# Kernel tuning notes

Hardware: AMD Instinct MI355X
Metric: run time of the kernel (lower is better)

The kernel has to match this reference:

```python
import jax, jax.numpy as jnp
from jax import lax
import numpy as np

D_MODEL = 1024
BATCH = 8
SEQ = 2048
DEPTH = 2
DEC_BATCH = 128
DEC_SEQ = 8

N_META = 16
EPS = 1e-6
D_FF = 2816
N_BRANCH = 4
BRANCH_WIDTH = 256

DN_HEADS = 4
DN_DK = 64
DN_DV = 64
DN_QK = DN_HEADS * DN_DK
DN_VW = DN_HEADS * DN_DV
DN_CONV = 4
DN_CHUNK = 64

S5_WIDTH = 256
S5_GROUP = 16
S5_GROUPS = S5_WIDTH // S5_GROUP
S5_STATE = 64

LRU_WIDTH = 256
LRU_BLOCKS = 4
LRU_BLOCK = LRU_WIDTH // LRU_BLOCKS
LRU_CONV = 4
LRU_C = 8.0

CV_WIDTH = 256
CV_KERNEL = 31

IN_SIZES = (DN_QK, DN_QK, DN_VW, DN_VW, DN_HEADS, DN_HEADS, S5_WIDTH, LRU_WIDTH, LRU_WIDTH, CV_WIDTH, CV_WIDTH, N_BRANCH * D_MODEL)
N_IN = 2 * DN_QK + 2 * DN_VW + 2 * DN_HEADS + S5_WIDTH + 2 * LRU_WIDTH + 2 * CV_WIDTH + N_BRANCH * D_MODEL


def rmsnorm(x, g):
    xf = x.astype(jnp.float32)
    y = xf * lax.rsqrt(jnp.mean(xf * xf, axis=-1, keepdims=True) + EPS)
    return (y * g.astype(jnp.float32)).astype(x.dtype)


def layernorm(x, g, b):
    xf = x.astype(jnp.float32)
    xc = xf - jnp.mean(xf, axis=-1, keepdims=True)
    y = xc * lax.rsqrt(jnp.mean(xc * xc, axis=-1, keepdims=True) + EPS)
    return (y * g.astype(jnp.float32) + b.astype(jnp.float32)).astype(x.dtype)


def l2norm(x):
    return x * lax.rsqrt(jnp.sum(x * x, axis=-1, keepdims=True) + EPS)


def swiglu(x, w_gu, w_down):
    gate, up = jnp.split(x @ w_gu, 2, axis=-1)
    return (jax.nn.silu(gate) * up) @ w_down


def causal_dwconv(buf, x, w):
    k_width, ch = w.shape
    xf = jnp.concatenate([buf.astype(x.dtype), x], axis=1)
    y = lax.conv_general_dilated(xf, w[:, None, :].astype(x.dtype), window_strides=(1,), padding='VALID',
                                 dimension_numbers=('NWC', 'WIO', 'NWC'), feature_group_count=ch)
    return y, xf[:, xf.shape[1] - (k_width - 1):]


def linear_scan(a, b):
    def combine(e1, e2):
        a1, b1 = e1
        a2, b2 = e2
        return a1 * a2, a2 * b1 + b2
    return lax.associative_scan(combine, (a, b), axis=1)[1]


def to_chunks(a, n, c):
    bsz, _, h = a.shape[:3]
    a = a.reshape(bsz, n, c, h, *a.shape[3:])
    return jnp.moveaxis(jnp.moveaxis(a, 1, 0), 3, 2)


def gated_delta_rule(q, k, v, g, beta, s0):
    bsz, t, h, dk = q.shape
    dv = v.shape[-1]
    c = min(DN_CHUNK, t)
    pad = (-t) % c
    n = (t + pad) // c

    def lpad(a):
        return jnp.pad(a, [(0, 0), (pad, 0)] + [(0, 0)] * (a.ndim - 2))

    qc = to_chunks(lpad(q * dk ** -0.5), n, c)
    kc = to_chunks(lpad(k), n, c)
    vc = to_chunks(lpad(v), n, c)
    bc = to_chunks(lpad(beta), n, c)
    gc = jnp.cumsum(to_chunks(lpad(g), n, c), axis=-1)
    causal = jnp.tril(jnp.ones((c, c), bool))
    strict = jnp.tril(jnp.ones((c, c), bool), -1)
    diff = gc[..., :, None] - gc[..., None, :]
    decay = jnp.where(causal, jnp.exp(jnp.where(causal, diff, 0.0)), 0.0)
    kb = kc * bc[..., None]
    lower = jnp.where(strict, jnp.einsum('nbhid,nbhjd->nbhij', kb, kc) * decay, 0.0)
    rhs = jnp.concatenate([vc * bc[..., None], kb * jnp.exp(gc)[..., None]], axis=-1)
    sol = lax.linalg.triangular_solve(lower + jnp.eye(c, dtype=q.dtype), rhs, left_side=True, lower=True)
    u_c, w_c = sol[..., :dv], sol[..., dv:]
    intra = jnp.where(causal, jnp.einsum('nbhid,nbhjd->nbhij', qc, kc) * decay, 0.0)

    def step(s, inp):
        qi, ki, ui, wi, ai, gi = inp
        v_new = ui - jnp.einsum('bhck,bhkv->bhcv', wi, s)
        o = (jnp.einsum('bhck,bhkv->bhcv', qi * jnp.exp(gi)[..., None], s)
             + jnp.einsum('bhij,bhjv->bhiv', ai, v_new))
        g_last = gi[..., -1]
        k_dec = ki * jnp.exp(g_last[..., None] - gi)[..., None]
        s = s * jnp.exp(g_last)[..., None, None] + jnp.einsum('bhck,bhcv->bhkv', k_dec, v_new)
        return s, o

    s_fin, o = lax.scan(step, s0, (qc, kc, u_c, w_c, intra, gc))
    o = jnp.moveaxis(jnp.moveaxis(o, 2, 3), 0, 1).reshape(bsz, n * c, h, dv)[:, pad:]
    return o, s_fin


def delta_branch(q_in, k_in, v_in, z, b_in, a_in, conv_buf, s0, conv_w, a_log, dt_bias, norm_g):
    bsz, t, _ = q_in.shape
    f32 = jnp.float32
    qkv, new_buf = causal_dwconv(conv_buf, jnp.concatenate([q_in, k_in, v_in], axis=-1), conv_w)
    qkv = jax.nn.silu(qkv.astype(f32))
    q, k, v = jnp.split(qkv, [DN_QK, 2 * DN_QK], axis=-1)
    q = l2norm(q.reshape(bsz, t, DN_HEADS, DN_DK))
    k = l2norm(k.reshape(bsz, t, DN_HEADS, DN_DK))
    v = v.reshape(bsz, t, DN_HEADS, DN_DV)
    beta = jax.nn.sigmoid(b_in.astype(f32))
    g = -jnp.exp(a_log.astype(f32)) * jax.nn.softplus(a_in.astype(f32) + dt_bias.astype(f32))
    o, s_new = gated_delta_rule(q, k, v, g, beta, s0.astype(f32))
    o = o * lax.rsqrt(jnp.mean(o * o, axis=-1, keepdims=True) + EPS) * norm_g.astype(f32)
    o = o * jax.nn.silu(z.astype(f32).reshape(bsz, t, DN_HEADS, DN_DV))
    return o.reshape(bsz, t, DN_VW).astype(q_in.dtype), new_buf, s_new.astype(s0.dtype)


def s5_branch(u, h0_re, h0_im, lam_re, lam_im, log_step, b_re, b_im, c_re, c_im, d_skip, w_glu, b_glu):
    bsz, t, _ = u.shape
    f32 = jnp.float32
    uf = u.astype(f32).reshape(bsz, t, S5_GROUPS, S5_GROUP)
    lam_re = lam_re.astype(f32)
    lam_im = lam_im.astype(f32)
    dt = jnp.exp(log_step.astype(f32))[:, None]
    mag = jnp.exp(lam_re * dt)
    lb_re = mag * jnp.cos(lam_im * dt)
    lb_im = mag * jnp.sin(lam_im * dt)
    den = lam_re * lam_re + lam_im * lam_im
    cf_re = ((lb_re - 1.0) * lam_re + lb_im * lam_im) / den
    cf_im = (lb_im * lam_re - (lb_re - 1.0) * lam_im) / den
    bu_re = jnp.einsum('btgc,gpc->btgp', uf, b_re.astype(f32))
    bu_im = jnp.einsum('btgc,gpc->btgp', uf, b_im.astype(f32))
    x_re = cf_re * bu_re - cf_im * bu_im
    x_im = cf_re * bu_im + cf_im * bu_re
    h0r = h0_re.astype(f32)
    h0i = h0_im.astype(f32)
    x_re = x_re.at[:, 0].add(lb_re * h0r - lb_im * h0i)
    x_im = x_im.at[:, 0].add(lb_re * h0i + lb_im * h0r)
    a_re = jnp.broadcast_to(lb_re, x_re.shape)
    a_im = jnp.broadcast_to(lb_im, x_im.shape)

    def combine(e1, e2):
        a1r, a1i, b1r, b1i = e1
        a2r, a2i, b2r, b2i = e2
        return (a1r * a2r - a1i * a2i, a1r * a2i + a1i * a2r,
                a2r * b1r - a2i * b1i + b2r, a2r * b1i + a2i * b1r + b2i)

    _, _, h_re, h_im = lax.associative_scan(combine, (a_re, a_im, x_re, x_im), axis=1)
    y = (jnp.einsum('btgp,gcp->btgc', h_re, c_re.astype(f32)) - jnp.einsum('btgp,gcp->btgc', h_im, c_im.astype(f32))
         + d_skip.astype(f32).reshape(S5_GROUPS, S5_GROUP) * uf)
    y = jax.nn.gelu(y.reshape(bsz, t, S5_WIDTH))
    ga, gb = jnp.split(y @ w_glu.astype(f32) + b_glu.astype(f32), 2, axis=-1)
    out = ga * jax.nn.sigmoid(gb)
    return out.astype(u.dtype), h_re[:, -1].astype(h0_re.dtype), h_im[:, -1].astype(h0_im.dtype)


def lru_branch(x_in, gate_in, conv_buf, h0, conv_w, conv_b, w_a, b_a, w_x, b_x, lam):
    bsz, t, _ = x_in.shape
    f32 = jnp.float32
    xc, new_buf = causal_dwconv(conv_buf, x_in, conv_w)
    xf = xc.astype(f32) + conv_b.astype(f32)
    xb = xf.reshape(bsz, t, LRU_BLOCKS, LRU_BLOCK)
    r = jax.nn.sigmoid(jnp.einsum('btnc,ncd->btnd', xb, w_a.astype(f32)).reshape(bsz, t, LRU_WIDTH) + b_a.astype(f32))
    i = jax.nn.sigmoid(jnp.einsum('btnc,ncd->btnd', xb, w_x.astype(f32)).reshape(bsz, t, LRU_WIDTH) + b_x.astype(f32))
    log_a = -LRU_C * r * jax.nn.softplus(-lam.astype(f32))
    a = jnp.exp(log_a)
    b = jnp.sqrt(-jnp.expm1(2.0 * log_a)) * (i * xf)
    b = b.at[:, 0].add(a[:, 0] * h0.astype(f32))
    h = linear_scan(a, b)
    out = h * jax.nn.gelu(gate_in.astype(f32))
    return out.astype(x_in.dtype), new_buf, h[:, -1].astype(h0.dtype)


def conv_branch(val, gate, conv_buf, conv_w, conv_b, ln_g, ln_b):
    glu = val * jax.nn.sigmoid(gate)
    y, new_buf = causal_dwconv(conv_buf, glu, conv_w)
    y = layernorm(y + conv_b.astype(y.dtype), ln_g, ln_b)
    return jax.nn.silu(y), new_buf


def decoder_layer(x, st, p):
    s_dn, s_dnc, s_re, s_im, s_lru, s_lruc, s_cv = st
    x = x + 0.5 * swiglu(rmsnorm(x, p['ffn1_norm']), p['ffn1_w_gu'], p['ffn1_w_down'])
    u = rmsnorm(x, p['mix_norm'])
    z = u @ p['w_in']
    dq, dk, dv, dz, db, da, su, lx, lg, cval, cgate, zg = jnp.split(z, np.cumsum(IN_SIZES)[:-1].tolist(), axis=-1)
    oa, n_dnc, n_dn = delta_branch(dq, dk, dv, dz, db, da, s_dnc, s_dn, p['dn_conv_w'], p['dn_a_log'],
                                   p['dn_dt_bias'], p['dn_norm'])
    ob, n_re, n_im = s5_branch(su, s_re, s_im, p['s5_lam_re'], p['s5_lam_im'], p['s5_log_step'], p['s5_b_re'],
                               p['s5_b_im'], p['s5_c_re'], p['s5_c_im'], p['s5_d'], p['s5_w_glu'], p['s5_b_glu'])
    oc, n_lruc, n_lru = lru_branch(lx, lg, s_lruc, s_lru, p['lru_conv_w'], p['lru_conv_b'], p['lru_w_a'],
                                   p['lru_b_a'], p['lru_w_x'], p['lru_b_x'], p['lru_lam'])
    od, n_cv = conv_branch(cval, cgate, s_cv, p['cv_conv_w'], p['cv_conv_b'], p['cv_ln_g'], p['cv_ln_b'])
    branches = jnp.stack([oa, ob, oc, od], axis=-2)
    proj = jnp.einsum('btnc,ncd->btnd', branches, p['w_branch'])
    gates = jax.nn.sigmoid(zg.reshape(*zg.shape[:-1], N_BRANCH, D_MODEL))
    x = x + jnp.sum(gates * proj, axis=-2) @ p['w_out']
    x = x + 0.5 * swiglu(rmsnorm(x, p['ffn2_norm']), p['ffn2_w_gu'], p['ffn2_w_down'])
    return x, (n_dn, n_dnc, n_re, n_im, n_lru, n_lruc, n_cv)
# ... rest of the reference not shown
```

## Files before the change

kernel.hip:

```cpp
#include <hip/hip_runtime.h>
#include <hip/hip_bf16.h>
#include <hip/hip_cooperative_groups.h>
#include <cstdio>
namespace cg = cooperative_groups;

typedef unsigned short u16;
using bf16x8 = __attribute__((ext_vector_type(8))) short;
using f32x4 = __attribute__((ext_vector_type(4))) float;
using u32x4 = __attribute__((ext_vector_type(4))) unsigned int;
#define DEV __device__ __forceinline__

struct P { const float* in[46]; float* out; char* ws; };

constexpr int NTOK = 17536, TP = 2064, NPR = 16512, ZW = 2304, MT = 137;
constexpr size_t OFF_X = 65536;
constexpr size_t OFF_W = OFF_X + (size_t)NTOK * 1024 * 4;
constexpr size_t W_GU1 = 0, W_DN1 = 5767168, W_INM = 8650752, W_ING = 11010048, W_BR = 15204352, W_OUT = 16252928,
                 W_GLU = 17301504, W_GU2 = 17432576, W_DN2 = 23199744, W_END = 26083328;
constexpr size_t OFF_XN = OFF_W + W_END * 2;
constexpr size_t OFF_BA = OFF_XN + (size_t)NTOK * 1024 * 2;
constexpr size_t OFF_D = OFF_BA + (size_t)NTOK * 8 * 4;
constexpr size_t D_H = 0, D_ZM = 0, D_M = 0, D_BR = 80805888, D_LA = 116719616, D_LB = 125698048, D_Y5 = 134676480;
constexpr size_t WS_NEED = OFF_D + 143654912;
constexpr size_t OFF_GAMMA = 1024;
// ... 317 lines not shown
        for (int mi = 0; mi < 4; ++mi)
#pragma unroll
          for (int ni = 0; ni < 4; ++ni)
            acc[mi][nh * 4 + ni] = __builtin_amdgcn_mfma_f32_16x16x32_bf16(a[mi], b[ni], acc[mi][nh * 4 + ni], 0, 0, 0);
      }
    }
  }
}
DEV void dual_tile256(const u16* A, const u16* Wt, int mt, int nt, u16* out, u16* sA, u16* sB) {
  f32x4 acc[4][8];
#pragma unroll
  for (int i = 0; i < 4; ++i)
#pragma unroll
    for (int j = 0; j < 8; ++j) acc[i][j] = (f32x4){0.f, 0.f, 0.f, 0.f};
  gemm_acc256(A + (size_t)mt * 128 * 1024, 1024, Wt + (size_t)nt * 256 * 1024, 1024, 1024, acc, sA, sB);
  const int tid0 = tid_(); const int lane = tid0 & 63, w = tid0 >> 6, wm = w >> 1, wn = w & 1;
#pragma unroll
  for (int mi = 0; mi < 4; ++mi)
#pragma unroll
    for (int np = 0; np < 4; ++np) {
      const int col = (nt * 2 + wn) * 64 + np * 16 + (lane & 15);
#pragma unroll
      for (int j = 0; j < 4; ++j) {
        const int row = mt * 128 + wm * 64 + mi * 16 + (lane >> 4) * 4 + j;
        out[(size_t)row * 2816 + col] = f2bf(siluf_(acc[mi][2 * np][j]) * acc[mi][2 * np + 1][j]);
      }
    }
}
DEV void zm_tile256(const u16* A, const u16* Wt, int mt, int nt, u16* Zm, u16* sA, u16* sB) {
  f32x4 acc[4][8];
#pragma unroll
  for (int i = 0; i < 4; ++i)
#pragma unroll
    for (int j = 0; j < 8; ++j) acc[i][j] = (f32x4){0.f, 0.f, 0.f, 0.f};
  gemm_acc256(A + (size_t)mt * 128 * 1024, 1024, Wt + (size_t)nt * 256 * 1024, 1024, 1024, acc, sA, sB);
  const int tid0 = tid_(); const int lane = tid0 & 63, w = tid0 >> 6, wm = w >> 1, wn = w & 1;
#pragma unroll
  for (int mi = 0; mi < 4; ++mi)
#pragma unroll
    for (int ni = 0; ni < 8; ++ni) {
      const int col = nt * 256 + wn * 128 + ni * 16 + (lane & 15);
#pragma unroll
      for (int j = 0; j < 4; ++j) {
        const int row = mt * 128 + wm * 64 + mi * 16 + (lane >> 4) * 4 + j;
        Zm[(size_t)row * ZW + col] = f2bf(acc[mi][ni][j]);
      }
    }
}
DEV void g4_tile(const P& p, int mt, int nt, u16* sA, u16* sB) {
  const u16* BR = (const u16*)(p.ws + OFF_D + D_BR);
  const u16* XN = (const u16*)(p.ws + OFF_XN);
  const u16* Wb = (const u16*)(p.ws + OFF_W) + W_BR;
  const u16* Wg = (const u16*)(p.ws + OFF_W) + W_ING;
  u16* M = (u16*)(p.ws + OFF_D + D_M);
  f32x4 accM[4][2];
#pragma unroll
  for (int i = 0; i < 4; ++i)
#pragma unroll
    for (int j = 0; j < 2; ++j) accM[i][j] = (f32x4){0.f, 0.f, 0.f, 0.f};
#pragma unroll 1
  for (int n = 0; n < 4; ++n) {
    unsigned gate[4][2][2];
    {
      f32x4 accG[4][2];
#pragma unroll
      for (int i = 0; i < 4; ++i)
#pragma unroll
        for (int j = 0; j < 2; ++j) accG[i][j] = (f32x4){0.f, 0.f, 0.f, 0.f};
      gemm_acc<64>(XN + (size_t)mt * 128 * 1024, 1024, Wg + ((size_t)n * 1024 + nt * 64) * 1024, 1024, 1024, accG, sA, sB);
#pragma unroll
      for (int i = 0; i < 4; ++i)
#pragma unroll
        for (int j = 0; j < 2; ++j) {
          gate[i][j][0] = pack2(sigm(accG[i][j][0]), sigm(accG[i][j][1]));
          gate[i][j][1] = pack2(sigm(accG[i][j][2]), sigm(accG[i][j][3]));
        }
    }
    f32x4 accP[4][2];
#pragma unroll
    for (int i = 0; i < 4; ++i)
#pragma unroll
      for (int j = 0; j < 2; ++j) accP[i][j] = (f32x4){0.f, 0.f, 0.f, 0.f};
    gemm_acc<64>(BR + (size_t)mt * 128 * 1024 + n * 256, 1024, Wb + ((size_t)n * 1024 + nt * 64) * 256, 256, 256, accP, sA, sB);
#pragma unroll
    for (int i = 0; i < 4; ++i)
#pragma unroll
      for (int j = 0; j < 2; ++j) {
        accM[i][j][0] += bflo(gate[i][j][0]) * accP[i][j][0];
        accM[i][j][1] += bfhi(gate[i][j][0]) * accP[i][j][1];
        accM[i][j][2] += bflo(gate[i][j][1]) * accP[i][j][2];
        accM[i][j][3] += bfhi(gate[i][j][1]) * accP[i][j][3];
      }
  }
  const int tid0 = tid_(); const int lane = tid0 & 63, w = tid0 >> 6, wm = w >> 1, wn = w & 1;
#pragma unroll
  for (int mi = 0; mi < 4; ++mi)
#pragma unroll
    for (int ni = 0; ni < 2; ++ni) {
      const int col = nt * 64 + wn * 32 + ni * 16 + (lane & 15);
#pragma unroll
      for (int j = 0; j < 4; ++j) {
        const int row = mt * 128 + wm * 64 + mi * 16 + (lane >> 4) * 4 + j;
        M[(size_t)row * 1024 + col] = f2bf(accM[mi][ni][j]);
      }
    }
}

DEV void dn_conv16(const u16* __restrict__ Zm, const float* __restrict__ buf, const float* __restrict__ cw, int rowbase, int t, int c,
                   float (&o)[16]) {
#pragma unroll
  for (int e = 0; e < 16; ++e) o[e] = 0.f;
#pragma unroll
  for (int tap = 0; tap < 4; ++tap) {
    const int tau = t - 3 + tap;
    float x[16];
    if (tau >= 0) {
      const uint4* z = (const uint4*)(Zm + (size_t)(rowbase + tau) * ZW + c);
      unpack16(z[0], z[1], x);
    } else if (buf) {
      const float4* bb = (const float4*)(buf + (3 + tau) * 768 + c);
#pragma unroll
      for (int q = 0; q < 4; ++q) { float4 f = bb[q]; x[q * 4] = f.x; x[q * 4 + 1] = f.y; x[q * 4 + 2] = f.z; x[q * 4 + 3] = f.w; }
    } else {
#pragma unroll
      for (int e = 0; e < 16; ++e) x[e] = 0.f;
    }
    const float4* w4 = (const float4*)(cw + tap * 768 + c);
#pragma unroll
    for (int q = 0; q < 4; ++q) {
      float4 f = w4[q];
      o[q * 4] += f.x * x[q * 4]; o[q * 4 + 1] += f.y * x[q * 4 + 1]; o[q * 4 + 2] += f.z * x[q * 4 + 2]; o[q * 4 + 3] += f.w * x[q * 4 + 3];
    }
  }
#pragma unroll
  for (int e = 0; e < 16; ++e) o[e] = siluf_(o[e]);
}

DEV void delta_pre(const P& p, int l, int idx, float* smem) {
  float* sq = smem;
  float* sk = smem + 64 * 68;
  float* sL = smem + 2 * 64 * 68;
  float* sbeta = sL + 4096;
  float* sg = sbeta + 64;
  float* sgc = sg + 64;
  int s, h, j, pad, T;
  if (idx < 1056) { s = idx / 132; int r = idx - s * 132; h = r / 33; j = r - h * 33; pad = 48; T = TP; }
  else { int r = idx - 1056; s = 8 + (r >> 2); h = r & 3; j = 0; pad = 56; T = 8; }
  const int tid = tid_();
  const u16* Zm = (const u16*)(p.ws + OFF_D + D_ZM);
  const float* BA = (const float*)(p.ws + OFF_BA);
  const float* cw = p.in[15] + l * 4 * 768;
  const float* buf = (s >= 8) ? p.in[3] + (size_t)(l * 128 + (s - 8)) * 3 * 768 : nullptr;
  const int rowbase = rowbase_of(s);
  u16* wsb = (u16*)p.out + (size_t)idx * 20480;
  float* gamma = (float*)(p.ws + OFF_GAMMA);
  {
    const int i = tid >> 2, dq = (tid & 3) * 16;
    const int t = j * 64 + i - pad;
    float qv[16], kv[16];
    float sq_ = 0.f, sk_ = 0.f;
    if (t >= 0) {
      dn_conv16(Zm, buf, cw, rowbase, t, h * 64 + dq, qv);
      dn_conv16(Zm, buf, cw, rowbase, t, 256 + h * 64 + dq, kv);
#pragma unroll
      for (int e = 0; e < 16; ++e) { sq_ += qv[e] * qv[e]; sk_ += kv[e] * kv[e]; }
    } else {
#pragma unroll
      for (int e = 0; e < 16; ++e) { qv[e] = 0.f; kv[e] = 0.f; }
    }
    sq_ += __shfl_xor(sq_, 1, 64); sq_ += __shfl_xor(sq_, 2, 64);
    sk_ += __shfl_xor(sk_, 1, 64); sk_ += __shfl_xor(sk_, 2, 64);
    const float qs = rsqrtf(sq_ + 1e-6f) * 0.125f, ks = rsqrtf(sk_ + 1e-6f);
#pragma unroll
    for (int e = 0; e < 16; ++e) { sq[i * 68 + dq + e] = qv[e] * qs; sk[i * 68 + dq + e] = kv[e] * ks; }
  }
  if (tid < 64) {
    const int t = j * 64 + tid - pad;
    float be = 0.f, g = 0.f;
    if (t >= 0) {
      const float* ba = BA + (size_t)(rowbase + t) * 8;
      be = sigm(ba[h]);
      float a = ba[4 + h] + p.in[17][l * 4 + h];
      g = -expf(p.in[16][l * 4 + h]) * softplusf_(a);
    }
    sbeta[tid] = be;
    sg[tid] = g;
  }
  __syncthreads();
  if (tid < 64) {
    float c = 0.f;
    for (int i2 = 0; i2 <= tid; ++i2) c += sg[i2];
    sgc[tid] = c;
  }
  __syncthreads();
  {
    const int ti = tid >> 4, tj = tid & 15;
    float aL[4][4], aI[4][4];
#pragma unroll
    for (int a = 0; a < 4; ++a)
#pragma unroll
      for (int b = 0; b < 4; ++b) { aL[a][b] = 0.f; aI[a][b] = 0.f; }
    for (int d = 0; d < 64; d += 4) {
      float4 qa[4], ka[4], kb[4];
#pragma unroll
      for (int a = 0; a < 4; ++a) { qa[a] = *(const float4*)&sq[(ti + 16 * a) * 68 + d]; ka[a] = *(const float4*)&sk[(ti + 16 * a) * 68 + d]; }
#pragma unroll
      for (int b = 0; b < 4; ++b) kb[b] = *(const float4*)&sk[(tj + 16 * b) * 68 + d];
#pragma unroll
      for (int a = 0; a < 4; ++a)
#pragma unroll
        for (int b = 0; b < 4; ++b) {
          aL[a][b] += ka[a].x * kb[b].x + ka[a].y * kb[b].y + ka[a].z * kb[b].z + ka[a].w * kb[b].w;
          aI[a][b] += qa[a].x * kb[b].x + qa[a].y * kb[b].y + qa[a].z * kb[b].z + qa[a].w * kb[b].w;
        }
    }
#pragma unroll
    for (int a = 0; a < 4; ++a)
#pragma unroll
      for (int b = 0; b < 4; ++b) {
        const int i = ti + 16 * a, jj = tj + 16 * b;
        const float dec = (jj <= i) ? __expf(sgc[i] - sgc[jj]) : 0.f;
        sL[i * 64 + jj] = (jj < i) ? aL[a][b] * sbeta[i] * dec : 0.f;
        wsb[3 * 4096 + i * 64 + jj] = f2bf(aI[a][b] * dec);
      }
  }
  for (int e = tid; e < 4096; e += 256) {
    const int i = e >> 6, d = e & 63;
    wsb[2 * 4096 + e] = f2bf(sq[i * 68 + d] * __expf(sgc[i]));
  }
  for (int e = tid; e < 4096; e += 256) {
    const int d = e >> 6, i = e & 63;
    wsb[4 * 4096 + e] = f2bf(sk[i * 68 + d] * __expf(sgc[63] - sgc[i]));
  }
  if (tid == 0) gamma[idx] = __expf(sgc[63]);
  __syncthreads();
  {
    const int i = tid >> 2, dq = (tid & 3) * 16;
    const int t = j * 64 + i - pad;
    float vv[16];
    if (t >= 0) dn_conv16(Zm, buf, cw, rowbase, t, 512 + h * 64 + dq, vv);
    else {
#pragma unroll
      for (int e = 0; e < 16; ++e) vv[e] = 0.f;
    }
    const float be = sbeta[i], eg = be * __expf(sgc[i]);
#pragma unroll
    for (int e = 0; e < 16; ++e) { sq[i * 68 + dq + e] = vv[e] * be; sk[i * 68 + dq + e] *= eg; }
  }
  __syncthreads();
  {
    float* arr = (tid < 128) ? sq : sk;
    const int col = (tid >> 1) & 63, hf = tid & 1;
    for (int i = 1; i < 64; ++i) {
      float acc = 0.f;
      for (int j0 = hf * 4; j0 < i; j0 += 8) {
        const float4 l4 = *(const float4*)&sL[i * 64 + j0];
        acc -= l4.x * arr[j0 * 68 + col] + l4.y * arr[(j0 + 1) * 68 + col] + l4.z * arr[(j0 + 2) * 68 + col] + l4.w * arr[(j0 + 3) * 68 + col];
      }
      acc += __shfl_xor(acc, 1, 64);
      if (hf == 0) arr[i * 68 + col] += acc;
    }
  }
  __syncthreads();
  for (int e = tid; e < 4096; e += 256) {
    const int i = e >> 6, d = e & 63;
    wsb[e] = f2bf(sq[i * 68 + d]);
    wsb[4096 + e] = f2bf(sk[i * 68 + d]);
  }
  if (h == 0 && j == (s < 8 ? 32 : 0)) {
    float* o = st_out(p, O_PDCONV, O_SDCONV, l, s, 3 * 768);
    for (int e = tid; e < 3 * 768; e += 256) {
      const int r = e / 768, c = e - r * 768;
      o[e] = bf2f(Zm[(size_t)(rowbase + T - 3 + r) * ZW + c]);
    }
  }
}

DEV void mm64(const float* __restrict__ A, const float* __restrict__ B, float (&acc)[4][4], int ti, int tj) {
#pragma unroll 4
  for (int kk = 0; kk < 64; kk += 4) {
    float4 a[4], b[4];
#pragma unroll
    for (int x = 0; x < 4; ++x) a[x] = *(const float4*)&A[(ti + 16 * x) * 68 + kk];
#pragma unroll
    for (int y = 0; y < 4; ++y) b[y] = *(const float4*)&B[(kk + y) * 64 + tj * 4];
#pragma unroll
    for (int x = 0; x < 4; ++x) {
      acc[x][0] += a[x].x * b[0].x + a[x].y * b[1].x + a[x].z * b[2].x + a[x].w * b[3].x;
      acc[x][1] += a[x].x * b[0].y + a[x].y * b[1].y + a[x].z * b[2].y + a[x].w * b[3].y;
      acc[x][2] += a[x].x * b[0].z + a[x].y * b[1].z + a[x].z * b[2].z + a[x].w * b[3].z;
      acc[x][3] += a[x].x * b[0].w + a[x].y * b[1].w + a[x].z * b[2].w + a[x].w * b[3].w;
    }
  }
}
DEV void storeA16(float* sA, uint4 r0, uint4 r1) {
  const int tid = tid_();
  float x[16];
  unpack16(r0, r1, x);
  float* d = sA + (tid >> 2) * 68 + (tid & 3) * 16;
#pragma unroll
  for (int q = 0; q < 4; ++q) *(float4*)(d + q * 4) = make_float4(x[q * 4], x[q * 4 + 1], x[q * 4 + 2], x[q * 4 + 3]);
}

DEV void delta_seq(const P& p, int l, int s, int h, float* smem) {
  float* sS = smem;
  float* sV = smem + 4096;
  float* sA = smem + 8192;
  const int tid = tid_(), ti = tid >> 4, tj = tid & 15;
  const int n = (s < 8) ? 33 : 1, pad = (s < 8) ? 48 : 56;
  const int item0 = (s < 8) ? (s * 4 + h) * 33 : 1056 + (s - 8) * 4 + h;
  const int rowbase = rowbase_of(s);
  const float* s0 = (s >= 8) ? p.in[2] + (size_t)((l * 128 + (s - 8)) * 4 + h) * 4096 : nullptr;
  for (int e = tid; e < 4096; e += 256) sS[e] = s0 ? s0[e] : 0.f;
  const u16* wsb = (const u16*)p.out + (size_t)item0 * 20480;
  const float* gamma = (const float*)(p.ws + OFF_GAMMA) + item0;
  const u16* Zm = (const u16*)(p.ws + OFF_D + D_ZM);
  u16* BR = (u16*)(p.ws + OFF_D + D_BR);
  const float4 ng = *(const float4*)(p.in[18] + l * 64 + tj * 4);
  uint4 r0, r1;
  { const uint4* src = (const uint4*)(wsb + 4096 + tid * 16); r0 = src[0]; r1 = src[1]; }
  for (int j = 0; j < n; ++j) {
    const u16* it = wsb + (size_t)j * 20480;
    uint2 uu_pf[4], zz_pf[4];
#pragma unroll
    for (int a = 0; a < 4; ++a) {
      const int i = ti + 16 * a;
      uu_pf[a] = *(const uint2*)(it + i * 64 + tj * 4);
      const int t = j * 64 + i - pad;
      zz_pf[a] = (t >= 0) ? *(const uint2*)(Zm + (size_t)(rowbase + t) * ZW + 768 + h * 64 + tj * 4) : make_uint2(0u, 0u);
    }
    const float gm = gamma[j];
    __syncthreads();
    storeA16(sA, r0, r1);
    __syncthreads();
    { const uint4* src = (const uint4*)(it + 2 * 4096 + tid * 16); r0 = src[0]; r1 = src[1]; }
    float acc[4][4];
#pragma unroll
    for (int a = 0; a < 4; ++a)
#pragma unroll
      for (int c = 0; c < 4; ++c) acc[a][c] = 0.f;
    mm64(sA, sS, acc, ti, tj);
#pragma unroll
    for (int a = 0; a < 4; ++a) {
      const int i = ti + 16 * a;
      const uint2 uu = uu_pf[a];
      *(float4*)&sV[i * 64 + tj * 4] = make_float4(bflo(uu.x) - acc[a][0], bfhi(uu.x) - acc[a][1], bflo(uu.y) - acc[a][2], bfhi(uu.y) - acc[a][3]);
    }
    __syncthreads();
    storeA16(sA, r0, r1);
    __syncthreads();
    { const uint4* src = (const uint4*)(it + 3 * 4096 + tid * 16); r0 = src[0]; r1 = src[1]; }
    float o[4][4];
#pragma unroll
    for (int a = 0; a < 4; ++a)
#pragma unroll
      for (int c = 0; c < 4; ++c) o[a][c] = 0.f;
    mm64(sA, sS, o, ti, tj);
    __syncthreads();
    storeA16(sA, r0, r1);
    __syncthreads();
    { const uint4* src = (const uint4*)(it + 4 * 4096 + tid * 16); r0 = src[0]; r1 = src[1]; }
    mm64(sA, sV, o, ti, tj);
#pragma unroll
    for (int a = 0; a < 4; ++a) {
      const int i = ti + 16 * a;
      const int t = j * 64 + i - pad;
      float ss = o[a][0] * o[a][0] + o[a][1] * o[a][1] + o[a][2] * o[a][2] + o[a][3] * o[a][3];
      ss += __shfl_xor(ss, 1, 64); ss += __shfl_xor(ss, 2, 64); ss += __shfl_xor(ss, 4, 64); ss += __shfl_xor(ss, 8, 64);
      if (t >= 0) {
        const float inv = rsqrtf(ss * (1.f / 64.f) + 1e-6f);
        const size_t row = (size_t)(rowbase + t);
        const uint2 zz = zz_pf[a];
        float y0 = o[a][0] * inv * ng.x * siluf_(bflo(zz.x));
        float y1 = o[a][1] * inv * ng.y * siluf_(bfhi(zz.x));
        float y2 = o[a][2] * inv * ng.z * siluf_(bflo(zz.y));
        float y3 = o[a][3] * inv * ng.w * siluf_(bfhi(zz.y));
        uint2 ov; ov.x = pack2(y0, y1); ov.y = pack2(y2, y3);
        *(uint2*)(BR + row * 1024 + h * 64 + tj * 4) = ov;
      }
    }
    __syncthreads();
    storeA16(sA, r0, r1);
    __syncthreads();
    if (j + 1 < n) { const uint4* src = (const uint4*)(it + 20480 + 4096 + tid * 16); r0 = src[0]; r1 = src[1]; }
#pragma unroll
    for (int a = 0; a < 4; ++a)
#pragma unroll
      for (int c = 0; c < 4; ++c) acc[a][c] = 0.f;
    mm64(sA, sV, acc, ti, tj);
#pragma unroll
    for (int a = 0; a < 4; ++a) {
      float4* sp = (float4*)&sS[(ti + 16 * a) * 64 + tj * 4];
      float4 old = *sp;
      *sp = make_float4(gm * old.x + acc[a][0], gm * old.y + acc[a][1], gm * old.z + acc[a][2], gm * old.w + acc[a][3]);
    }
  }
  __syncthreads();
  float* so = st_out(p, O_PDELTA, O_SDELTA, l, s, 4 * 4096) + h * 4096;
  for (int e = tid; e < 4096; e += 256) so[e] = sS[e];
}

DEV void s5_block(const P& p, int l, int s, int gq, float* smem) {
  const int tid = tid_(), lane = tid & 63;
  const int w = __builtin_amdgcn_readfirstlane(tid >> 6);
  const int g = gq * 4 + w;
  float* sC = smem + w * 3248;
  float* sH = sC + 2080;
  float* sU = sH + 1040;
  const int T = (s < 8) ? TP : 8;
  const int rowbase = rowbase_of(s);
  const u16* Zm = (const u16*)(p.ws + OFF_D + D_ZM);
  u16* Y5 = (u16*)(p.ws + OFF_D + D_Y5);
  const int lg_ = l * 16 + g;
  const float lr = p.in[19][lg_ * 64 + lane], li = p.in[20][lg_ * 64 + lane];
  const float dt = expf(p.in[21][lg_]);
  const float mag = expf(lr * dt);
  const float lbr = mag * cosf(li * dt), lbi = mag * sinf(li * dt);
  const float den = lr * lr + li * li;
  const float cfr = ((lbr - 1.f) * lr + lbi * li) / den, cfi = (lbi * lr - (lbr - 1.f) * li) / den;
  float xr_c[16], xi_c[16];
  {
    const float4* br4 = (const float4*)(p.in[22] + ((size_t)lg_ * 64 + lane) * 16);
    const float4* bi4 = (const float4*)(p.in[23] + ((size_t)lg_ * 64 + lane) * 16);
#pragma unroll
    for (int q = 0; q < 4; ++q) {
      float4 a = br4[q], b = bi4[q];
      xr_c[q * 4] = cfr * a.x - cfi * b.x; xi_c[q * 4] = cfr * b.x + cfi * a.x;
      xr_c[q * 4 + 1] = cfr * a.y - cfi * b.y; xi_c[q * 4 + 1] = cfr * b.y + cfi * a.y;
      xr_c[q * 4 + 2] = cfr * a.z - cfi * b.z; xi_c[q * 4 + 2] = cfr * b.z + cfi * a.z;
      xr_c[q * 4 + 3] = cfr * a.w - cfi * b.w; xi_c[q * 4 + 3] = cfr * b.w + cfi * a.w;
    }
  }
  for (int e = lane; e < 1024; e += 64) {
    const int c = e >> 6, pp = e & 63;
    sC[(c * 65 + pp) * 2] = p.in[24][(size_t)lg_ * 1024 + e];
    sC[(c * 65 + pp) * 2 + 1] = p.in[25][(size_t)lg_ * 1024 + e];
  }
  float hr = 0.f, hi = 0.f;
  if (s >= 8) {
    hr = p.in[4][((size_t)(l * 128 + (s - 8)) * 16 + g) * 64 + lane];
    hi = p.in[5][((size_t)(l * 128 + (s - 8)) * 16 + g) * 64 + lane];
  }
  const int ytt = lane >> 3, cp = (lane & 7) * 2;
  const float d0 = p.in[26][l * 256 + g * 16 + cp], d1 = p.in[26][l * 256 + g * 16 + cp + 1];
  const u16* ubase = Zm + (size_t)rowbase * ZW + 1024 + g * 16 + (size_t)(lane >> 1) * ZW + (lane & 1) * 8;
  uint4 pu = make_uint4(0u, 0u, 0u, 0u);
  if (lane < 16) pu = *(const uint4*)(ubase);
  if (lane < 16) {
    float* d = sU + (lane >> 1) * 16 + (lane & 1) * 8;
    *(float4*)(d) = make_float4(bflo(pu.x), bfhi(pu.x), bflo(pu.y), bfhi(pu.y));
    *(float4*)(d + 4) = make_float4(bflo(pu.z), bfhi(pu.z), bflo(pu.w), bfhi(pu.w));
  }
  for (int t0 = 0; t0 < T; t0 += 8) {
    __syncthreads();
    if (lane < 16 && t0 + 8 < T) pu = *(const uint4*)(ubase + (size_t)(t0 + 8) * ZW);
#pragma unroll 2
    for (int tt = 0; tt < 8; ++tt) {
      const float4 u0 = *(const float4*)(sU + tt * 16), u1 = *(const float4*)(sU + tt * 16 + 4), u2 = *(const float4*)(sU + tt * 16 + 8),
                   u3 = *(const float4*)(sU + tt * 16 + 12);
      const float u[16] = {u0.x, u0.y, u0.z, u0.w, u1.x, u1.y, u1.z, u1.w, u2.x, u2.y, u2.z, u2.w, u3.x, u3.y, u3.z, u3.w};
      float xr = 0.f, xi = 0.f;
#pragma unroll
      for (int c = 0; c < 16; ++c) { xr += xr_c[c] * u[c]; xi += xi_c[c] * u[c]; }
      const float nr = lbr * hr - lbi * hi + xr;
      const float ni = lbr * hi + lbi * hr + xi;
      hr = nr; hi = ni;
      *(float2*)&sH[(tt * 65 + lane) * 2] = make_float2(hr, hi);
    }
    __syncthreads();
    float y0 = 0.f, y1 = 0.f;
#pragma unroll 8
    for (int pp = 0; pp < 64; ++pp) {
      const float2 hv = *(const float2*)&sH[(ytt * 65 + pp) * 2];
      const float2 c0 = *(const float2*)&sC[(cp * 65 + pp) * 2];
      const float2 c1 = *(const float2*)&sC[((cp + 1) * 65 + pp) * 2];
      y0 += hv.x * c0.x - hv.y * c0.y;
      y1 += hv.x * c1.x - hv.y * c1.y;
    }
    const size_t row = (size_t)(rowbase + t0 + ytt);
    const float2 uy = *(const float2*)(sU + ytt * 16 + cp);
    y0 = geluf_(y0 + d0 * uy.x);
    y1 = geluf_(y1 + d1 * uy.y);
    *(unsigned*)(Y5 + row * 256 + g * 16 + cp) = pack2(y0, y1);
    if (lane < 16 && t0 + 8 < T) {
      float* d = sU + (lane >> 1) * 16 + (lane & 1) * 8;
      *(float4*)(d) = make_float4(bflo(pu.x), bfhi(pu.x), bflo(pu.y), bfhi(pu.y));
      *(float4*)(d + 4) = make_float4(bflo(pu.z), bfhi(pu.z), bflo(pu.w), bfhi(pu.w));
    }
  }
  st_out(p, O_PS5RE, O_SS5RE, l, s, 1024)[g * 64 + lane] = hr;
  st_out(p, O_PS5IM, O_SS5IM, l, s, 1024)[g * 64 + lane] = hi;
}


DEV void s5_prompt(const P& p, int l, int s, int g, float* smem) {
  const int tid = tid_(), lane = tid & 63;
  const int w = __builtin_amdgcn_readfirstlane(tid >> 6);
  float* sC = smem;
  float* sE = smem + 2080;
  float* sH = smem + 2080 + 512 + w * 1168;
  float* sU = sH + 1040;
  const int rowbase = rowbase_of(s);
  const int tbeg = w * 512, tend = (w == 3) ? TP : tbeg + 512;
  const u16* Zm = (const u16*)(p.ws + OFF_D + D_ZM);
  u16* Y5 = (u16*)(p.ws + OFF_D + D_Y5);
  const int lg_ = l * 16 + g;
  const float lr = p.in[19][lg_ * 64 + lane], li = p.in[20][lg_ * 64 + lane];
  const float dt = expf(p.in[21][lg_]);
  const float mag = expf(lr * dt);
  const float lbr = mag * cosf(li * dt), lbi = mag * sinf(li * dt);
  const float den = lr * lr + li * li;
  const float cfr = ((lbr - 1.f) * lr + lbi * li) / den, cfi = (lbi * lr - (lbr - 1.f) * li) / den;
  float xr_c[16], xi_c[16];
  {
    const float4* br4 = (const float4*)(p.in[22] + ((size_t)lg_ * 64 + lane) * 16);
    const float4* bi4 = (const float4*)(p.in[23] + ((size_t)lg_ * 64 + lane) * 16);
#pragma unroll
    for (int q = 0; q < 4; ++q) {
      float4 a = br4[q], b = bi4[q];
      xr_c[q * 4] = cfr * a.x - cfi * b.x; xi_c[q * 4] = cfr * b.x + cfi * a.x;
      xr_c[q * 4 + 1] = cfr * a.y - cfi * b.y; xi_c[q * 4 + 1] = cfr * b.y + cfi * a.y;
      xr_c[q * 4 + 2] = cfr * a.z - cfi * b.z; xi_c[q * 4 + 2] = cfr * b.z + cfi * a.z;
      xr_c[q * 4 + 3] = cfr * a.w - cfi * b.w; xi_c[q * 4 + 3] = cfr * b.w + cfi * a.w;
    }
  }
  for (int e = tid; e < 1024; e += 256) {
    const int c = e >> 6, pp = e & 63;
    sC[(c * 65 + pp) * 2] = p.in[24][(size_t)lg_ * 1024 + e];
    sC[(c * 65 + pp) * 2 + 1] = p.in[25][(size_t)lg_ * 1024 + e];
  }
  const u16* ubase = Zm + (size_t)rowbase * ZW + 1024 + g * 16 + (size_t)(lane >> 1) * ZW + (lane & 1) * 8;
  float hr = 0.f, hi = 0.f;
  if (w < 3) {
    uint4 pu = make_uint4(0u, 0u, 0u, 0u);
    if (lane < 16) pu = *(const uint4*)(ubase + (size_t)tbeg * ZW);
    for (int t0 = tbeg; t0 < tend; t0 += 8) {
      if (lane < 16) {
        float* d = sU + (lane >> 1) * 16 + (lane & 1) * 8;
        *(float4*)(d) = make_float4(bflo(pu.x), bfhi(pu.x), bflo(pu.y), bfhi(pu.y));
        *(float4*)(d + 4) = make_float4(bflo(pu.z), bfhi(pu.z), bflo(pu.w), bfhi(pu.w));
      }
      if (lane < 16 && t0 + 8 < tend) pu = *(const uint4*)(ubase + (size_t)(t0 + 8) * ZW);
      __builtin_amdgcn_wave_barrier();
#pragma unroll 2
      for (int tt = 0; tt < 8; ++tt) {
        const float4 u0 = *(const float4*)(sU + tt * 16), u1 = *(const float4*)(sU + tt * 16 + 4), u2 = *(const float4*)(sU + tt * 16 + 8),
                     u3 = *(const float4*)(sU + tt * 16 + 12);
        const float u[16] = {u0.x, u0.y, u0.z, u0.w, u1.x, u1.y, u1.z, u1.w, u2.x, u2.y, u2.z, u2.w, u3.x, u3.y, u3.z, u3.w};
        float xr = 0.f, xi = 0.f;
#pragma unroll
        for (int c = 0; c < 16; ++c) { xr += xr_c[c] * u[c]; xi += xi_c[c] * u[c]; }
        const float nr = lbr * hr - lbi * hi + xr;
        const float ni = lbr * hi + lbi * hr + xi;
        hr = nr; hi = ni;
      }
      __builtin_amdgcn_wave_barrier();
    }
    *(float2*)&sE[(w * 64 + lane) * 2] = make_float2(hr, hi);
  }
  __syncthreads();
  {
    const float m512 = expf(lr * dt * 512.f);
    const float pr = m512 * cosf(li * dt * 512.f), pi = m512 * sinf(li * dt * 512.f);
    float Hr = 0.f, Hi = 0.f;
    for (int k = 0; k < w; ++k) {
      const float2 e = *(const float2*)&sE[(k * 64 + lane) * 2];
      const float nr = pr * Hr - pi * Hi + e.x, ni = pr * Hi + pi * Hr + e.y;
      Hr = nr; Hi = ni;
    }
    hr = Hr; hi = Hi;
  }
  const int ytt = lane >> 3, cp = (lane & 7) * 2;
  const float d0 = p.in[26][l * 256 + g * 16 + cp], d1 = p.in[26][l * 256 + g * 16 + cp + 1];
  {
    uint4 pu = make_uint4(0u, 0u, 0u, 0u);
    if (lane < 16) pu = *(const uint4*)(ubase + (size_t)tbeg * ZW);
    for (int t0 = tbeg; t0 < tend; t0 += 8) {
      if (lane < 16) {
        float* d = sU + (lane >> 1) * 16 + (lane & 1) * 8;
        *(float4*)(d) = make_float4(bflo(pu.x), bfhi(pu.x), bflo(pu.y), bfhi(pu.y));
        *(float4*)(d + 4) = make_float4(bflo(pu.z), bfhi(pu.z), bflo(pu.w), bfhi(pu.w));
      }
      if (lane < 16 && t0 + 8 < tend) pu = *(const uint4*)(ubase + (size_t)(t0 + 8) * ZW);
      __builtin_amdgcn_wave_barrier();
#pragma unroll 2
      for (int tt = 0; tt < 8; ++tt) {
        const float4 u0 = *(const float4*)(sU + tt * 16), u1 = *(const float4*)(sU + tt * 16 + 4), u2 = *(const float4*)(sU + tt * 16 + 8),
                     u3 = *(const float4*)(sU + tt * 16 + 12);
        const float u[16] = {u0.x, u0.y, u0.z, u0.w, u1.x, u1.y, u1.z, u1.w, u2.x, u2.y, u2.z, u2.w, u3.x, u3.y, u3.z, u3.w};
        float xr = 0.f, xi = 0.f;
#pragma unroll
        for (int c = 0; c < 16; ++c) { xr += xr_c[c] * u[c]; xi += xi_c[c] * u[c]; }
        const float nr = lbr * hr - lbi * hi + xr;
        const float ni = lbr * hi + lbi * hr + xi;
        hr = nr; hi = ni;
        *(float2*)&sH[(tt * 65 + lane) * 2] = make_float2(hr, hi);
      }
      __builtin_amdgcn_wave_barrier();
      float y0 = 0.f, y1 = 0.f;
#pragma unroll 8
      for (int pp = 0; pp < 64; ++pp) {
        const float2 hv = *(const float2*)&sH[(ytt * 65 + pp) * 2];
        const float2 c0 = *(const float2*)&sC[(cp * 65 + pp) * 2];
        const float2 c1 = *(const float2*)&sC[((cp + 1) * 65 + pp) * 2];
        y0 += hv.x * c0.x - hv.y * c0.y;
        y1 += hv.x * c1.x - hv.y * c1.y;
      }
      const size_t row = (size_t)(rowbase + t0 + ytt);
      const float2 uy = *(const float2*)(sU + ytt * 16 + cp);
      y0 = geluf_(y0 + d0 * uy.x);
      y1 = geluf_(y1 + d1 * uy.y);
      *(unsigned*)(Y5 + row * 256 + g * 16 + cp) = pack2(y0, y1);
      __builtin_amdgcn_wave_barrier();
    }
  }
  if (w == 3) {
    st_out(p, O_PS5RE, O_SS5RE, l, s, 1024)[g * 64 + lane] = hr;
    st_out(p, O_PS5IM, O_SS5IM, l, s, 1024)[g * 64 + lane] = hi;
  }
}

DEV float lru_xin(const P& p, const u16* Zm, int l, int s, int rowbase, int tau, int c) {
  if (tau >= 0) return bf2f(Zm[(size_t)(rowbase + tau) * ZW + 1280 + c]);
  if (s >= 8) return p.in[7][((size_t)(l * 128 + (s - 8)) * 3 + (3 + tau)) * 256 + c];
  return 0.f;
}
DEV void lru_pass1(const P& p, int l, int s, int t0, float* smem) {
  float* sX = smem;
  const int c = tid_();
  const int T = (s < 8) ? TP : 8;
  const int nT = min(32, T - t0);
  const int rowbase = rowbase_of(s);
  const u16* Zm = (const u16*)(p.ws + OFF_D + D_ZM);
  u16* LA = (u16*)(p.ws + OFF_D + D_LA);
  u16* LB = (u16*)(p.ws + OFF_D + D_LB);
  const float w0 = p.in[29][(l * 4 + 0) * 256 + c], w1 = p.in[29][(l * 4 + 1) * 256 + c], w2 = p.in[29][(l * 4 + 2) * 256 + c],
              w3 = p.in[29][(l * 4 + 3) * 256 + c];
  const float cb = p.in[30][l * 256 + c];
  float xm3 = lru_xin(p, Zm, l, s, rowbase, t0 - 3, c), xm2 = lru_xin(p, Zm, l, s, rowbase, t0 - 2, c),
        xm1 = lru_xin(p, Zm, l, s, rowbase, t0 - 1, c);
  u16 xin[32];
#pragma unroll
  for (int tt = 0; tt < 32; ++tt) xin[tt] = (tt < nT) ? Zm[(size_t)(rowbase + t0 + tt) * ZW + 1280 + c] : (u16)0;
#pragma unroll
  for (int tt = 0; tt < 32; ++tt) {
    const float x0 = bf2f(xin[tt]);
    sX[tt * 256 + c] = (tt < nT) ? (w0 * xm3 + w1 * xm2 + w2 * xm1 + w3 * x0 + cb) : 0.f;
    xm3 = xm2; xm2 = xm1; xm1 = x0;
  }
  __syncthreads();
  const int blk = __builtin_amdgcn_readfirstlane(c >> 6), d = c & 63;
  const float* wa = p.in[31] + (size_t)(l * 4 + blk) * 4096;
  const float* wx = p.in[33] + (size_t)(l * 4 + blk) * 4096;
  const float ba = p.in[32][l * 256 + c], bx = p.in[34][l * 256 + c];
  const float sp = softplusf_(-p.in[35][l * 256 + c]);
  for (int b8 = 0; b8 * 8 < nT; ++b8) {
    float ra[8], ia[8];
#pragma unroll
    for (int tt = 0; tt < 8; ++tt) { ra[tt] = 0.f; ia[tt] = 0.f; }
#pragma unroll 4
    for (int k = 0; k < 64; ++k) {
      const float wav = wa[k * 64 + d], wxv = wx[k * 64 + d];
#pragma unroll
      for (int tt = 0; tt < 8; ++tt) {
        const float xv = sX[(b8 * 8 + tt) * 256 + blk * 64 + k];
        ra[tt] += xv * wav; ia[tt] += xv * wxv;
      }
    }
#pragma unroll
    for (int tt = 0; tt < 8; ++tt) {
      const int t = b8 * 8 + tt;
      if (t < nT) {
        const float r = sigm(ra[tt] + ba), ig = sigm(ia[tt] + bx);
        const float la = -8.f * r * sp;
        const float bb = sqrtf(-expm1f(2.f * la)) * (ig * sX[t * 256 + c]);
        const size_t row = (size_t)(rowbase + t0 + t);
        LA[row * 256 + c] = f2bf(la);
        LB[row * 256 + c] = f2bf(bb);
      }
    }
  }
  if (t0 + nT == T) {
    float* o = st_out(p, O_PLRUC, O_SLRUC, l, s, 3 * 256);
#pragma unroll
    for (int r = 0; r < 3; ++r) o[r * 256 + c] = lru_xin(p, Zm, l, s, rowbase, T - 3 + r, c);
  }
}
DEV void lru_pass2(const P& p, int l, int s) {
  const int c = tid_();
  const int T = (s < 8) ? TP : 8;
  const int rowbase = rowbase_of(s);
  const u16* Zm = (const u16*)(p.ws + OFF_D + D_ZM);
// ... 230 lines not shown
```

Baseline: 6.760 ms.

## Keep DeltaNet chunk matrices as bf16 in three LDS buffers, fewer barriers

The sequential DeltaNet chunk loop now stores the W, Q, intra-chunk and K operand matrices as raw bf16 in three padded shared-memory buffers, instead of unpacking each one to fp32 into a single reused buffer. Three of the four operands are staged together, so most of the per-chunk barrier pairs go away and the next chunk's operands are prefetched into registers earlier. In exchange, the matmul now converts bf16 to fp32 inside its inner loop, and more registers are held across the loop for the prefetched operands, which may reduce occupancy.

```diff
diff --git a/kernel.hip b/kernel.hip
--- a/kernel.hip
+++ b/kernel.hip
@@ -643,10 +643,38 @@
   for (int q = 0; q < 4; ++q) *(float4*)(d + q * 4) = make_float4(x[q * 4], x[q * 4 + 1], x[q * 4 + 2], x[q * 4 + 3]);
 }
 
+DEV void mm64h(const u16* __restrict__ A, const float* __restrict__ B, float (&acc)[4][4], int ti, int tj) {
+#pragma unroll 4
+  for (int kk = 0; kk < 64; kk += 4) {
+    float4 a[4], b[4];
+#pragma unroll
+    for (int x = 0; x < 4; ++x) {
+      const uint2 av = *(const uint2*)&A[(ti + 16 * x) * 72 + kk];
+      a[x] = make_float4(bflo(av.x), bfhi(av.x), bflo(av.y), bfhi(av.y));
+    }
+#pragma unroll
+    for (int y = 0; y < 4; ++y) b[y] = *(const float4*)&B[(kk + y) * 64 + tj * 4];
+#pragma unroll
+    for (int x = 0; x < 4; ++x) {
+      acc[x][0] += a[x].x * b[0].x + a[x].y * b[1].x + a[x].z * b[2].x + a[x].w * b[3].x;
+      acc[x][1] += a[x].x * b[0].y + a[x].y * b[1].y + a[x].z * b[2].y + a[x].w * b[3].y;
+      acc[x][2] += a[x].x * b[0].z + a[x].y * b[1].z + a[x].z * b[2].z + a[x].w * b[3].z;
+      acc[x][3] += a[x].x * b[0].w + a[x].y * b[1].w + a[x].z * b[2].w + a[x].w * b[3].w;
+    }
+  }
+}
+DEV void store16h(u16* sA, uint4 r0, uint4 r1) {
+  const int tid = tid_();
+  uint4* d = (uint4*)(sA + (tid >> 2) * 72 + (tid & 3) * 16);
+  d[0] = r0; d[1] = r1;
+}
+
 DEV void delta_seq(const P& p, int l, int s, int h, float* smem) {
   float* sS = smem;
   float* sV = smem + 4096;
-  float* sA = smem + 8192;
+  u16* sA0 = (u16*)(smem + 8192);
+  u16* sA1 = sA0 + 64 * 72;
+  u16* sA2 = sA1 + 64 * 72;
   const int tid = tid_(), ti = tid >> 4, tj = tid & 15;
   const int n = (s < 8) ? 33 : 1, pad = (s < 8) ? 48 : 56;
   const int item0 = (s < 8) ? (s * 4 + h) * 33 : 1056 + (s - 8) * 4 + h;
@@ -658,8 +686,14 @@
   const u16* Zm = (const u16*)(p.ws + OFF_D + D_ZM);
   u16* BR = (u16*)(p.ws + OFF_D + D_BR);
   const float4 ng = *(const float4*)(p.in[18] + l * 64 + tj * 4);
-  uint4 r0, r1;
-  { const uint4* src = (const uint4*)(wsb + 4096 + tid * 16); r0 = src[0]; r1 = src[1]; }
+  uint4 rw0, rw1, rq0, rq1, ri0, ri1, rk0, rk1;
+  {
+    const uint4* src = (const uint4*)(wsb + tid * 16);
+    rw0 = src[512]; rw1 = src[513];
+    rq0 = src[1024]; rq1 = src[1025];
+    ri0 = src[1536]; ri1 = src[1537];
+    rk0 = src[2048]; rk1 = src[2049];
+  }
   for (int j = 0; j < n; ++j) {
     const u16* it = wsb + (size_t)j * 20480;
     uint2 uu_pf[4], zz_pf[4];
@@ -672,15 +706,18 @@
     }
     const float gm = gamma[j];
     __syncthreads();
-    storeA16(sA, r0, r1);
-    __syncthreads();
-    { const uint4* src = (const uint4*)(it + 2 * 4096 + tid * 16); r0 = src[0]; r1 = src[1]; }
+    store16h(sA0, rw0, rw1); store16h(sA1, rq0, rq1); store16h(sA2, ri0, ri1);
+    __syncthreads();
+    if (j + 1 < n) {
+      const uint4* src = (const uint4*)(it + 20480 + tid * 16);
+      rw0 = src[512]; rw1 = src[513]; rq0 = src[1024]; rq1 = src[1025]; ri0 = src[1536]; ri1 = src[1537];
+    }
     float acc[4][4];
 #pragma unroll
     for (int a = 0; a < 4; ++a)
 #pragma unroll
       for (int c = 0; c < 4; ++c) acc[a][c] = 0.f;
-    mm64(sA, sS, acc, ti, tj);
+    mm64h(sA0, sS, acc, ti, tj);
 #pragma unroll
     for (int a = 0; a < 4; ++a) {
       const int i = ti + 16 * a;
@@ -688,20 +725,15 @@
       *(float4*)&sV[i * 64 + tj * 4] = make_float4(bflo(uu.x) - acc[a][0], bfhi(uu.x) - acc[a][1], bflo(uu.y) - acc[a][2], bfhi(uu.y) - acc[a][3]);
     }
     __syncthreads();
-    storeA16(sA, r0, r1);
-    __syncthreads();
-    { const uint4* src = (const uint4*)(it + 3 * 4096 + tid * 16); r0 = src[0]; r1 = src[1]; }
+    store16h(sA0, rk0, rk1);
+    if (j + 1 < n) { const uint4* src = (const uint4*)(it + 20480 + tid * 16); rk0 = src[2048]; rk1 = src[2049]; }
     float o[4][4];
 #pragma unroll
     for (int a = 0; a < 4; ++a)
 #pragma unroll
       for (int c = 0; c < 4; ++c) o[a][c] = 0.f;
-    mm64(sA, sS, o, ti, tj);
-    __syncthreads();
-    storeA16(sA, r0, r1);
-    __syncthreads();
-    { const uint4* src = (const uint4*)(it + 4 * 4096 + tid * 16); r0 = src[0]; r1 = src[1]; }
-    mm64(sA, sV, o, ti, tj);
+    mm64h(sA1, sS, o, ti, tj);
+    mm64h(sA2, sV, o, ti, tj);
 #pragma unroll
     for (int a = 0; a < 4; ++a) {
       const int i = ti + 16 * a;
@@ -721,14 +753,11 @@
       }
     }
     __syncthreads();
-    storeA16(sA, r0, r1);
-    __syncthreads();
-    if (j + 1 < n) { const uint4* src = (const uint4*)(it + 20480 + 4096 + tid * 16); r0 = src[0]; r1 = src[1]; }
 #pragma unroll
     for (int a = 0; a < 4; ++a)
 #pragma unroll
       for (int c = 0; c < 4; ++c) acc[a][c] = 0.f;
-    mm64(sA, sV, acc, ti, tj);
+    mm64h(sA0, sV, acc, ti, tj);
 #pragma unroll
     for (int a = 0; a < 4; ++a) {
       float4* sp = (float4*)&sS[(ti + 16 * a) * 64 + tj * 4];
```

Measured after the change: 6.732 ms. Within noise of the previous version (-0.4%).
